# Kernel tuning notes

Hardware: AMD Instinct MI355X
Metric: run time of the kernel (lower is better)

The kernel has to match this reference:

```python
"""Two-layer hybrid bidirectional encoder trunk with parallel head groups (Hymba-style).

Each layer, post-norm with DeepNorm residual scaling and adaLN conditioning:
  h   = x * (1 + scale1(c)) + shift1(c)
  x   = LayerNorm(alpha * x + (1 + gate1(c)) * W_out [A(h) | B(h) | C(h)])
  h   = x * (1 + scale2(c)) + shift2(c)
  x   = LayerNorm(alpha * x + (1 + gate2(c)) * SwiGLU(h))
with one combined input projection h @ W_in whose columns are partitioned among
  A: differential attention, 4 heads, dense bidirectional, swept in 128-query blocks
  B: LongNet dilated sliding-window attention, 6 heads, (window, dilation) in
     {(128,1),(512,4),(2048,16)}, symmetric, keys gathered by stride, branches
     combined by their softmax denominators
  C: windowed grouped-query attention (6 q heads / 2 kv heads), |t-s|<=128,
     learned per-head sink logit, banded 128-blocks
All attention heads use ALiBi (-m_h * |t-s|), slopes from one 16-head geometric set.
Inputs: x (BATCH, SEQ, D_MODEL), c (BATCH, D_MODEL), per-layer weights stacked on DEPTH.
Output: (BATCH, SEQ, D_MODEL).
"""
import math
import jax, jax.numpy as jnp
from jax import lax
import numpy as np

D_MODEL = 1024
BATCH = 8
SEQ = 4096
DEPTH = 2

HEAD_DIM = 64
A_HEADS = 4
A_QK_DIM = HEAD_DIM // 2
B_HEADS = 6
B_PATTERNS = ((128, 1), (512, 4), (2048, 16))
C_HEADS = 6
C_KV_HEADS = 2
C_HALF_WINDOW = 128
C_BLOCK = 128
Q_BLOCK = 128
N_ATTN_HEADS = A_HEADS + B_HEADS + C_HEADS
FFN_HIDDEN = -(-(8 * D_MODEL) // (3 * 256)) * 256
LN_EPS = 1e-5
NEG = -1e30

A_Q = A_HEADS * 2 * A_QK_DIM
A_K = A_HEADS * 2 * A_QK_DIM
A_V = A_HEADS * HEAD_DIM
B_Q = B_HEADS * HEAD_DIM
B_K = B_HEADS * HEAD_DIM
B_V = B_HEADS * HEAD_DIM
C_Q = C_HEADS * HEAD_DIM
C_K = C_KV_HEADS * HEAD_DIM
C_V = C_KV_HEADS * HEAD_DIM
IN_SPLITS = (A_Q, A_K, A_V, B_Q, B_K, B_V, C_Q, C_K, C_V)
IN_WIDTH = A_Q + A_K + A_V + B_Q + B_K + B_V + C_Q + C_K + C_V
VALUE_SLOTS = (2, 5, 8)


def split_points():
    pts, acc = [], 0
    for w in IN_SPLITS[:-1]:
        acc += w
        pts.append(acc)
    return pts


def alibi_slopes():
    s = (2.0 ** (-8.0 * np.arange(1, N_ATTN_HEADS + 1) / N_ATTN_HEADS)).astype(np.float32)
    s_c = jnp.asarray(s[:C_HEADS])
    s_a = jnp.asarray(s[C_HEADS:C_HEADS + A_HEADS])
    s_b = jnp.asarray(s[C_HEADS + A_HEADS:])
    return s_a, s_b, s_c


def layer_norm(x, g, b):
    xf = x.astype(jnp.float32)
    mu = jnp.mean(xf, axis=-1, keepdims=True)
    xc = xf - mu
    var = jnp.mean(xc * xc, axis=-1, keepdims=True)
    return (xc * lax.rsqrt(var + LN_EPS) * g + b).astype(x.dtype)


def rms_norm(x, g):
    xf = x.astype(jnp.float32)
    return xf * lax.rsqrt(jnp.mean(xf * xf, axis=-1, keepdims=True) + LN_EPS) * g


def banded_attention_stats(q, k, v, half, blk, slopes, dist_scale):
    """Symmetric banded attention |i-j| <= half (half <= blk) in blocks of blk queries.
    q: (B,G,R,L,dh); k,v: (B,G,L,dh); slopes: (G,R); ALiBi distance = dist_scale*|i-j|.
    Returns running max m (B,G,R,L), denominator l (B,G,R,L), unnormalised output o (B,G,R,L,dh)."""
    bsz, g, r, L, dh = q.shape
    nb = -(-L // blk)
    lp = nb * blk
    qb = jnp.pad(q, ((0, 0), (0, 0), (0, 0), (0, lp - L), (0, 0))).reshape(bsz, g, r, nb, blk, dh)
    pad = ((0, 0), (0, 0), (blk, lp - L + blk), (0, 0))
    kp = jnp.pad(k, pad)
    vp = jnp.pad(v, pad)

    def band(a):
        return jnp.concatenate(
            [a[:, :, o:o + lp].reshape(bsz, g, nb, blk, dh) for o in (0, blk, 2 * blk)], axis=3)

    kb = band(kp)
    vb = band(vp).astype(jnp.float32)
    s = jnp.einsum('bgrnqd,bgnkd->bgrnqk', qb, kb).astype(jnp.float32) * (dh ** -0.5)
    blk_start = jnp.arange(nb)[:, None] * blk
    qpos = blk_start + jnp.arange(blk)[None]
    kpos = blk_start - blk + jnp.arange(3 * blk)[None]
    dist = jnp.abs(qpos[:, :, None] - kpos[:, None, :])
    valid = (dist <= half) & (kpos >= 0)[:, None, :] & (kpos < L)[:, None, :]
    bias = -slopes.astype(jnp.float32)[:, :, None, None, None] * (dist.astype(jnp.float32) * dist_scale)
    s = jnp.where(valid, s + bias, NEG)
    m = jnp.max(s, axis=-1)
    p = jnp.exp(s - m[..., None])
    l = jnp.sum(p, axis=-1)
    o = jnp.einsum('bgrnqk,bgnkd->bgrnqd', p, vb)
    m = m.reshape(bsz, g, r, lp)[..., :L]
    l = l.reshape(bsz, g, r, lp)[..., :L]
    o = o.reshape(bsz, g, r, lp, dh)[:, :, :, :L]
    return m, l, o


def diff_attention(q, k, v, lam, slopes, subln_g, lambda_init):
    """Dense bidirectional differential attention. q,k: (B,H,T,2,dq); v: (B,H,T,dv)."""
    bsz, h, T, _, dq = q.shape
    dv = v.shape[-1]
    nb = T // Q_BLOCK
    qb = q.reshape(bsz, h, nb, Q_BLOCK, 2, dq).transpose(2, 0, 1, 3, 4, 5)
    vf = v.astype(jnp.float32)
    kpos = jnp.arange(T)
    sl = slopes.astype(jnp.float32)[None, :, None, None, None]

    def block(args):
        qi, i = args
        s = jnp.einsum('bhqmd,bhkmd->bhmqk', qi, k).astype(jnp.float32) * (dq ** -0.5)
        qpos = i * Q_BLOCK + jnp.arange(Q_BLOCK)
        dist = jnp.abs(qpos[:, None] - kpos[None, :]).astype(jnp.float32)
        p = jax.nn.softmax(s - sl * dist, axis=-1)
        w = p[:, :, 0] - lam * p[:, :, 1]
        return jnp.einsum('bhqk,bhkd->bhqd', w, vf)

    o = lax.map(block, (qb, jnp.arange(nb)))
    o = o.transpose(1, 2, 0, 3, 4).reshape(bsz, h, T, dv)
    return rms_norm(o, subln_g) * (1.0 - lambda_init)


def dilated_attention(q, k, v, slopes):
    """LongNet-style symmetric dilated attention. q,k,v: (B,H,T,dh) -> (B,H,T,dh)."""
    bsz, h, T, dh = q.shape
    ms, ls, os_ = [], [], []
    for window, dil in B_PATTERNS:
        half = (window // 2) // dil
        L = T // dil

        def stride(a):
            return a.reshape(bsz, h, L, dil, dh).transpose(0, 1, 3, 2, 4).reshape(bsz, h * dil, L, dh)

        m, l, o = banded_attention_stats(stride(q)[:, :, None], stride(k), stride(v), half, half,
                                         jnp.repeat(slopes, dil)[:, None], float(dil))
        ms.append(m[:, :, 0].reshape(bsz, h, dil, L).transpose(0, 1, 3, 2).reshape(bsz, h, T))
        ls.append(l[:, :, 0].reshape(bsz, h, dil, L).transpose(0, 1, 3, 2).reshape(bsz, h, T))
        os_.append(o[:, :, 0].reshape(bsz, h, dil, L, dh).transpose(0, 1, 3, 2, 4).reshape(bsz, h, T, dh))
    m_all = jnp.stack(ms)
    l_all = jnp.stack(ls)
    o_all = jnp.stack(os_)
    w = jnp.exp(m_all - jnp.max(m_all, axis=0, keepdims=True))
    return jnp.sum(w[..., None] * o_all, axis=0) / jnp.sum(w * l_all, axis=0)[..., None]


def sink_window_gqa(q, k, v, sink, slopes):
    """Windowed GQA with per-head sink logit. q: (B,T,C_Q); k,v: (B,T,C_K) -> (B,T,C_Q)."""
    bsz, T, _ = q.shape
    rep = C_HEADS // C_KV_HEADS
    q = q.reshape(bsz, T, C_KV_HEADS, rep, HEAD_DIM).transpose(0, 2, 3, 1, 4)
    k = k.reshape(bsz, T, C_KV_HEADS, HEAD_DIM).transpose(0, 2, 1, 3)
    v = v.reshape(bsz, T, C_KV_HEADS, HEAD_DIM).transpose(0, 2, 1, 3)
    m, l, o = banded_attention_stats(q, k, v, C_HALF_WINDOW, C_BLOCK,
                                     slopes.reshape(C_KV_HEADS, rep), 1.0)
    sk = sink.astype(jnp.float32).reshape(C_KV_HEADS, rep)[None, :, :, None]
    mx = jnp.maximum(m, sk)
    a = jnp.exp(m - mx)
    out = o * a[..., None] / (l * a + jnp.exp(sk - mx))[..., None]
    return out.transpose(0, 3, 1, 2, 4).reshape(bsz, T, C_HEADS * HEAD_DIM)


def token_mixer(h, w_in, lam, subln_g, sink, w_out, lambda_init):
    bsz, T, _ = h.shape
    proj = h @ w_in
    qa, ka, va, qb, kb, vb, qc, kc, vc = jnp.split(proj, split_points(), axis=-1)
    s_a, s_b, s_c = alibi_slopes()

    qa = qa.reshape(bsz, T, A_HEADS, 2, A_QK_DIM).transpose(0, 2, 1, 3, 4)
    ka = ka.reshape(bsz, T, A_HEADS, 2, A_QK_DIM).transpose(0, 2, 1, 3, 4)
    va = va.reshape(bsz, T, A_HEADS, HEAD_DIM).transpose(0, 2, 1, 3)
    lf = lam.astype(jnp.float32)
    lam_full = jnp.exp(jnp.sum(lf[0] * lf[1])) - jnp.exp(jnp.sum(lf[2] * lf[3])) + lambda_init
    oa = diff_attention(qa, ka, va, lam_full, s_a, subln_g.astype(jnp.float32), lambda_init)
    oa = oa.transpose(0, 2, 1, 3).reshape(bsz, T, A_V)

    def heads(a):
        return a.reshape(bsz, T, B_HEADS, HEAD_DIM).transpose(0, 2, 1, 3)
    ob = dilated_attention(heads(qb), heads(kb), heads(vb), s_b)
    ob = ob.transpose(0, 2, 1, 3).reshape(bsz, T, B_V)

    oc = sink_window_gqa(qc, kc, vc, sink, s_c)

    mixed = jnp.concatenate([oa, ob, oc], axis=-1).astype(h.dtype)
    return mixed @ w_out


def swiglu(h, w_gu, w_down):
    g, u = jnp.split(h @ w_gu, 2, axis=-1)
    return (jax.nn.silu(g) * u) @ w_down


def setup_inputs(seed: int = 0) -> dict:
    key = jax.random.key(seed)
    ks = jax.random.split(key, 13)
    beta = (8 * DEPTH) ** -0.25
    f32 = jnp.float32
    x = jax.random.normal(ks[0], (BATCH, SEQ, D_MODEL), f32)
    c = jax.random.normal(ks[1], (BATCH, D_MODEL), f32)
    w_ada = jax.random.normal(ks[2], (DEPTH, D_MODEL, 6 * D_MODEL), f32) * (0.1 * D_MODEL ** -0.5)
    b_ada = 0.02 * jax.random.normal(ks[3], (DEPTH, 6 * D_MODEL), f32)
    col_scale = np.ones((IN_WIDTH,), np.float32)
    off = 0
    for i, w in enumerate(IN_SPLITS):
        if i in VALUE_SLOTS:
            col_scale[off:off + w] = beta
        off += w
    w_in = jax.random.normal(ks[4], (DEPTH, D_MODEL, IN_WIDTH), f32) * (D_MODEL ** -0.5) * jnp.asarray(col_scale)
    lam = 0.1 * jax.random.normal(ks[5], (DEPTH, 4, A_QK_DIM), f32)
    subln_g = 1.0 + 0.02 * jax.random.normal(ks[6], (DEPTH, HEAD_DIM), f32)
    sink = 0.5 * jax.random.normal(ks[7], (DEPTH, C_HEADS), f32)
    w_out = jax.random.normal(ks[8], (DEPTH, D_MODEL, D_MODEL), f32) * (D_MODEL ** -0.5) * beta
    ln_g = 1.0 + 0.02 * jax.random.normal(ks[9], (DEPTH, 2, D_MODEL), f32)
    ln_b = 0.02 * jax.random.normal(ks[10], (DEPTH, 2, D_MODEL), f32)
    w_gu = jax.random.normal(ks[11], (DEPTH, D_MODEL, 2 * FFN_HIDDEN), f32) * (D_MODEL ** -0.5) * beta
    w_down = jax.random.normal(ks[12], (DEPTH, FFN_HIDDEN, D_MODEL), f32) * (FFN_HIDDEN ** -0.5) * beta
    return {"x": x, "c": c, "w_ada": w_ada, "b_ada": b_ada, "w_in": w_in, "lam": lam,
            "subln_g": subln_g, "sink": sink, "w_out": w_out, "ln_g": ln_g, "ln_b": ln_b,
            "w_gu": w_gu, "w_down": w_down}


def reference(x, c, w_ada, b_ada, w_in, lam, subln_g, sink, w_out, ln_g, ln_b, w_gu, w_down):
    alpha = (2 * DEPTH) ** 0.25
    for layer in range(DEPTH):
        lambda_init = 0.8 - 0.6 * math.exp(-0.3 * layer)
        mod = jax.nn.silu(c) @ w_ada[layer] + b_ada[layer]
        sh1, sc1, g1, sh2, sc2, g2 = [m[:, None, :] for m in jnp.split(mod, 6, axis=-1)]
        h = x * (1.0 + sc1) + sh1
        mix = token_mixer(h, w_in[layer], lam[layer], subln_g[layer], sink[layer], w_out[layer], lambda_init)
        x = layer_norm(alpha * x + (1.0 + g1) * mix, ln_g[layer, 0], ln_b[layer, 0])
        h = x * (1.0 + sc2) + sh2
        x = layer_norm(alpha * x + (1.0 + g2) * swiglu(h, w_gu[layer], w_down[layer]), ln_g[layer, 1], ln_b[layer, 1])
    return x
```

## Files before the change

### kernel.hip

```cpp
#include <hip/hip_runtime.h>
#include <hip/hip_cooperative_groups.h>
#include <cstdio>
#include <cstdint>
#define MK_FUSED 1
namespace pg8 {
#define PG8_LAS __attribute__((address_space(3)))
typedef unsigned short bf16_t;
typedef short bf16x8 __attribute__((ext_vector_type(8)));
typedef float f32x4 __attribute__((ext_vector_type(4)));
typedef unsigned u32x4 __attribute__((ext_vector_type(4)));
constexpr int BM = 256, BK = 64, HALF = 128, HTB = HALF * BK * 2  , STAGE_BYTES = 8 * HTB, NXCD = 8, WGM = 8;

__host__ __device__ __forceinline__ int lds_byte(int r, int c) { const int st = (r >> 4) * 2 + (c >> 5), rr = r & 15, cc = c & 31, ob = rr * 64 + cc * 2; return st * 1024 + (ob ^ (((ob >> 9) & 1) << 5)); }
__host__ __device__ __forceinline__ void stage_rc(int b, int& R, int& C) { const int st = b / 1024, sb = b % 1024, swz = sb ^ (((sb >> 9) & 1) << 5); R = (st >> 1) * 16 + swz / 64; C = (st & 1) * 32 + (swz % 64) / 2; }
__host__ __device__ __forceinline__ int perm32(int rho) { const int n = rho >> 4, i = rho & 15; return 8 * (i >> 2) + 4 * n + (i & 3); }

struct Unit { int pm, pn; };
struct Gemm { const bf16_t* A; const bf16_t* Bt; int M, N, K; };

struct StaticOrder {
    int nM, nN, nwg, G, c;
    __host__ __device__ void init(int M, int N, int G_, int c_) { nM = M / BM; nN = N / BM; nwg = nM * nN; G = G_; c = c_; }
    __host__ __device__ bool next(int i, Unit& u) const {
        const long L = (long)i * G + c; if (L >= nwg) return false;
// ... 347 lines not shown
        const f32x4* gr = (const f32x4*)g + F.lane; const f32x4* br = (const f32x4*)bb + F.lane;
#pragma unroll
        for (int j = 0; j < 4; ++j) { v[j] = v[j] * rstd * gr[64 * j] + br[64 * j]; xr[64 * j] = v[j]; }
        if (H) { const f32x4* sr = (const f32x4*)(sc + (size_t)b * NMOD) + F.lane; const f32x4* hr = (const f32x4*)(sh + (size_t)b * NMOD) + F.lane; u32x2* o8 = (u32x2*)(H + (size_t)m * D) + F.lane;
#pragma unroll
            for (int j = 0; j < 4; ++j) { const f32x4 h = v[j] * (sr[64 * j] + 1.0f) + hr[64 * j]; u32x2 w; w.x = cvtpk(h.x, h.y); w.y = cvtpk(h.z, h.w); o8[64 * j] = w; } }
    }
}

constexpr int VPITCH = 192;
constexpr int STG_BYTES = 32 * VPITCH;
constexpr int WAVE_LDS = STG_BYTES + 256;
constexpr int ACC_OFF = NWAVES * WAVE_LDS;
static_assert(ACC_OFF + 65536 + 2048 <= 131072, "attention LDS map");


template <int DQ>
DI void band_task(const bf16* Qp, const bf16* Kp, const bf16* Vp, int q0, int qstride, int nq, int k0, int kstride, int nkb, int W, float slope2, float scale2,
                  LAS unsigned char* stg, LAS float* scr, float& m_out, float& l_out, f32x16 (&o)[2], const int lane) {
    const int r32 = lane & 31, hi = lane >> 5;
    const bool qvalid = r32 < nq;
    const int qpos = q0 + r32 * qstride;
    const int qrow = qvalid ? qpos : q0;
    bf16x8 qf[DQ / 16];
#pragma unroll
    for (int ks = 0; ks < DQ / 16; ++ks) qf[ks] = *(const bf16x8*)(Qp + (size_t)qrow * NPROJ + ks * 16 + hi * 8);
    float m = NEGBIG, l = 0.f;
#pragma unroll
    for (int r = 0; r < 16; ++r) { o[0][r] = 0.f; o[1][r] = 0.f; }
    const LAS unsigned char* vbase = stg + (4 * hi + ((lane & 15) >> 2)) * VPITCH + ((lane >> 4) & 1) * 32 + (lane & 3) * 8;
    for (int nb = 0; nb < nkb; ++nb) {
        int kn = k0 + (nb * 32 + r32) * kstride; kn = kn < 0 ? 0 : (kn > T - 1 ? T - 1 : kn);
        bf16x8 kf[DQ / 16];
#pragma unroll
        for (int ks = 0; ks < DQ / 16; ++ks) kf[ks] = *(const bf16x8*)(Kp + (size_t)kn * NPROJ + ks * 16 + hi * 8);
#pragma unroll
        for (int i = 0; i < 4; ++i) { const int vr = (lane >> 3) + 8 * i; int vn = k0 + (nb * 32 + vr) * kstride; vn = vn < 0 ? 0 : (vn > T - 1 ? T - 1 : vn);
            const u32x4 v = *(const u32x4*)(Vp + (size_t)vn * NPROJ + (lane & 7) * 8);
            *(LAS u32x4*)(stg + vr * VPITCH + (lane & 7) * 16) = v; }
        asm volatile("" ::: "memory");
        f32x16 p;
#pragma unroll
        for (int r = 0; r < 16; ++r) p[r] = 0.f;
#pragma unroll
        for (int ks = 0; ks < DQ / 16; ++ks) p = __builtin_amdgcn_mfma_f32_32x32x16_bf16(kf[ks], qf[ks], p, 0, 0, 0);
        float mb = NEGBIG;
        const int kb0 = k0 + (nb * 32 + 4 * hi) * kstride;
#pragma unroll
        for (int r = 0; r < 16; ++r) { const int kp = kb0 + ((r & 3) + 8 * (r >> 2)) * kstride; int dist = qpos - kp; dist = dist < 0 ? -dist : dist;
            const bool ok = qvalid && kp >= 0 && kp < T && dist <= W;
            const float s = ok ? p[r] * scale2 - slope2 * (float)dist : NEGBIG; p[r] = s; mb = fmaxf(mb, s); }
        mb = fmaxf(mb, __shfl_xor(mb, 32));
        const float mn = fmaxf(m, mb), alpha = __builtin_amdgcn_exp2f(m - mn); m = mn;
        float ls = 0.f;
#pragma unroll
        for (int r = 0; r < 16; ++r) { const float e = p[r] > -1e29f ? __builtin_amdgcn_exp2f(p[r] - mn) : 0.f; p[r] = e; ls += e; }
        l = l * alpha + ls;
        asm volatile("" ::: "memory"); if (lane < 32) scr[r32] = alpha; asm volatile("" ::: "memory");
#pragma unroll
        for (int g = 0; g < 4; ++g) { const f32x4 a4 = *(const LAS f32x4*)(scr + 8 * g + 4 * hi);
#pragma unroll
            for (int e = 0; e < 4; ++e) { o[0][4 * g + e] *= a4[e]; o[1][4 * g + e] *= a4[e]; } }
        asm volatile("" ::: "memory");
#pragma unroll
        for (int s = 0; s < 2; ++s) {
            u32x4 pw; pw.x = cvtpk(p[8 * s], p[8 * s + 1]); pw.y = cvtpk(p[8 * s + 2], p[8 * s + 3]); pw.z = cvtpk(p[8 * s + 4], p[8 * s + 5]); pw.w = cvtpk(p[8 * s + 6], p[8 * s + 7]);
            const bf16x8 pa = __builtin_bit_cast(bf16x8, pw);
#pragma unroll
            for (int d0 = 0; d0 < 2; ++d0) {
                const v4i16_t lo = __builtin_amdgcn_ds_read_tr16_b64_v4i16((LAS v4i16_t*)(vbase + s * 16 * VPITCH + d0 * 64));
                const v4i16_t hh = __builtin_amdgcn_ds_read_tr16_b64_v4i16((LAS v4i16_t*)(vbase + s * 16 * VPITCH + 8 * VPITCH + d0 * 64));
                const bf16x8 vf = __builtin_shufflevector(lo, hh, 0, 1, 2, 3, 4, 5, 6, 7);
                o[d0] = __builtin_amdgcn_mfma_f32_32x32x16_bf16(pa, vf, o[d0], 0, 0, 0);
            }
        }
        asm volatile("" ::: "memory");
    }
    m_out = m; l_out = l;
}
DI void bcast_rows(LAS float* scr, float v, float (&out)[16], const int lane) {
    const int hi = lane >> 5;
    asm volatile("" ::: "memory"); if (lane < 32) scr[lane] = v; asm volatile("" ::: "memory");
#pragma unroll
    for (int g = 0; g < 4; ++g) { const f32x4 a4 = *(const LAS f32x4*)(scr + 8 * g + 4 * hi);
#pragma unroll
        for (int e = 0; e < 4; ++e) out[4 * g + e] = a4[e]; }
    asm volatile("" ::: "memory");
}
DI void store_o_tile(const f32x16 (&o)[2], bf16* MIXb  , int row0, int rstride, int col0, LAS unsigned char* stg, const int lane) {
    const int r32 = lane & 31, hi = lane >> 5;
    constexpr int OP = 144;
    asm volatile("" ::: "memory");
#pragma unroll
    for (int d0 = 0; d0 < 2; ++d0)
#pragma unroll
        for (int r = 0; r < 16; ++r) *(LAS unsigned short*)(stg + crow(r, hi) * OP + (d0 * 32 + r32) * 2) = (unsigned short)f2bf(o[d0][r]);
    asm volatile("" ::: "memory");
#pragma unroll
    for (int i = 0; i < 4; ++i) { const int row = (lane >> 3) + 8 * i; const u32x4 v = *(const LAS u32x4*)(stg + row * OP + (lane & 7) * 16);
        *(u32x4*)(MIXb + (size_t)(row0 + row * rstride) * D + col0 + (lane & 7) * 8) = v; }
    asm volatile("" ::: "memory");
}

constexpr int AK_OFF = ACC_OFF, AKB = 64 * 128, AV_OFF = AK_OFF + 2 * AKB, AVP = 192, AVB = 64 * AVP;
static_assert(AV_OFF + 2 * AVB <= 131072, "attention A LDS map");
constexpr float ATHR = 8.0f;
DI float max3f(float a, float b, float c) { return fmaxf(fmaxf(a, b), c); }
DI void attnA_unit(Frame& F, int layer, int b, int h, int qb, float lam_full, float omli, LAS unsigned char* stg, LAS float* scr) {
    const int lane = F.lane, r32 = lane & 31, hi = lane >> 5, tid = F.tid;
    const bf16* base = F.PROJ + (size_t)b * T * NPROJ;
    const float slope2 = slope_of(6 + h) * LOG2E;
    const int Q0 = qb * 256, qw0 = Q0 + F.wave * 32, q_lane = qw0 + r32;
    bf16x8 qf[2][2];
#pragma unroll
    for (int st = 0; st < 2; ++st)
#pragma unroll
        for (int ks = 0; ks < 2; ++ks) qf[st][ks] = *(const bf16x8*)(base + (size_t)q_lane * NPROJ + QA + h * 64 + st * 32 + ks * 16 + hi * 8);
    float brho[16];
#pragma unroll
    for (int r = 0; r < 16; ++r) brho[r] = slope2 * (float)crow(r, hi);
    float m[2] = {0.f, 0.f}, l[2] = {0.f, 0.f};
    f32x16 o[2][2];
// ... 89 lines not shown
    }
    float l0 = l[0] + __shfl_xor(l[0], 32), l1 = l[1] + __shfl_xor(l[1], 32);
    float f0[16], f1[16];
    bcast_rows(scr, 1.0f / l0, f0, lane); bcast_rows(scr, lam_full / l1, f1, lane);
    const float g0 = F.subln_g[layer * 64 + r32] * omli, g1 = F.subln_g[layer * 64 + 32 + r32] * omli;
#pragma unroll
    for (int r = 0; r < 16; ++r) {
        const float a = o[0][0][r] * f0[r] - o[1][0][r] * f1[r], c = o[0][1][r] * f0[r] - o[1][1][r] * f1[r];
        float ss = a * a + c * c;
        ss += __shfl_xor(ss, 1); ss += __shfl_xor(ss, 2); ss += __shfl_xor(ss, 4); ss += __shfl_xor(ss, 8); ss += __shfl_xor(ss, 16);
        const float rs = 1.0f / sqrtf(ss * (1.0f / 64.0f) + LN_EPS);
        o[0][0][r] = a * rs * g0; o[0][1][r] = c * rs * g1;
    }
    store_o_tile(o[0], F.MIX + (size_t)b * T * D, qw0, 1, OA + h * 64, stg, lane);
}
DI void attnC_task(Frame& F, int layer, int b, int hq, int q0, LAS unsigned char* stg, LAS float* scr) {
    const bf16* base = F.PROJ + (size_t)b * T * NPROJ; const int kvh = hq / 3;
    const float slope2 = slope_of(hq) * LOG2E, scale2 = 1.0f;
    f32x16 o[2]; float m, l;
    band_task<64>(base + QC + hq * 64, base + KC + kvh * 64, base + VC + kvh * 64, q0, 1, 32, q0 - 128, 1, 9, 128, slope2, scale2, stg, scr, m, l, o, F.lane);
    l += __shfl_xor(l, 32);
    const float sk2 = F.sink[layer * 6 + hq] * LOG2E, mx = fmaxf(m, sk2), a = __builtin_amdgcn_exp2f(m - mx);
    const float f = a / (l * a + __builtin_amdgcn_exp2f(sk2 - mx));
    float fr[16]; bcast_rows(scr, f, fr, F.lane);
#pragma unroll
    for (int r = 0; r < 16; ++r) { o[0][r] *= fr[r]; o[1][r] *= fr[r]; }
    store_o_tile(o, F.MIX + (size_t)b * T * D, q0, 1, OC + hq * 64, stg, F.lane);
}
template <int PS>
DI void attnB_pass(Frame& F, const bf16* Qp, const bf16* Kp, const bf16* Vp, bf16* MIXb, int colo, int p0, float slope2, float scale2, LAS unsigned char* stg, LAS float* scr) {
    constexpr int dil = PS == 0 ? 16 : (PS == 1 ? 4 : 1), ntask = PS == 0 ? 16 : 8, nq = PS == 0 ? 16 : 32;
    LAS float* accO = (LAS float*)(F.lds + ACC_OFF); LAS float* accM = accO + 256 * 64; LAS float* accL = accM + 256;
    const int lane = F.lane, r32 = lane & 31, hi = lane >> 5;
#pragma unroll 1
    for (int t = F.wave; t < ntask; t += NWAVES) {
        int qfirst;
        if (PS == 0) qfirst = p0 + t; else if (PS == 1) qfirst = p0 + (t & 3) + 128 * (t >> 2); else qfirst = p0 + 32 * t;
        f32x16 o[2]; float m, l;
        band_task<64>(Qp, Kp, Vp, qfirst, dil, nq, qfirst - 64 * dil, dil, 5, 64 * dil, slope2, scale2, stg, scr, m, l, o, F.lane);
        l += __shfl_xor(l, 32);
        const int rowloc0 = qfirst - p0;
        const int qloc = rowloc0 + r32 * dil;
        float fo = 0.f, ft = 1.f, mn = m, ln = l;
        if (PS > 0) { const float mo = accM[qloc], lo = accL[qloc]; mn = fmaxf(mo, m); fo = __builtin_amdgcn_exp2f(mo - mn); ft = __builtin_amdgcn_exp2f(m - mn); ln = lo * fo + l * ft; }
        if (PS == 2) { const float inv = 1.0f / ln; fo *= inv; ft *= inv; }
        else if (lane < nq) { accM[qloc] = mn; accL[qloc] = ln; }
        if (PS == 0) {
#pragma unroll
            for (int r = 0; r < 8; ++r) { LAS float* ap = accO + (rowloc0 + crow(r, hi) * dil) * 64 + r32; ap[0] = o[0][r]; ap[32] = o[1][r]; }
        } else {
            float fo_r[16], ft_r[16];
            bcast_rows(scr, fo, fo_r, F.lane); bcast_rows(scr, ft, ft_r, F.lane);
#pragma unroll
            for (int r = 0; r < 16; ++r) { LAS float* ap = accO + (rowloc0 + crow(r, hi) * dil) * 64 + r32;
// ... 10 lines not shown
    const float slope2 = slope_of(10 + hb) * LOG2E, scale2 = 1.0f;
    __syncthreads();
    attnB_pass<0>(F, Qp, Kp, Vp, MIXb, OB + hb * 64, p0, slope2, scale2, stg, scr);
    __syncthreads();
    attnB_pass<1>(F, Qp, Kp, Vp, MIXb, OB + hb * 64, p0, slope2, scale2, stg, scr);
    __syncthreads();
    attnB_pass<2>(F, Qp, Kp, Vp, MIXb, OB + hb * 64, p0, slope2, scale2, stg, scr);
}
DI void attn_phase(Frame& F, int layer) {
    LAS unsigned char* stg = F.lds + F.wave * WAVE_LDS; LAS float* scr = (LAS float*)(stg + STG_BYTES);
    const float* lam = F.lam + layer * 128;
    float d1 = F.lane < 32 ? lam[F.lane] * lam[32 + F.lane] : 0.f, d2 = F.lane < 32 ? lam[64 + F.lane] * lam[96 + F.lane] : 0.f;
    d1 = wave_sum(d1); d2 = wave_sum(d2);
    const float lambda_init = 0.8f - 0.6f * __expf(-0.3f * (float)layer);
    const float lam_full = __expf(d1) - __expf(d2) + lambda_init, omli = 1.0f - lambda_init;
    constexpr int NU_A = BATCH * 4 * (T / 256), NU_C = BATCH * (T / 256), NU_B = BATCH * 6 * (T / 256);
    for (int u = blockIdx.x; u < NU_A + NU_C + NU_B; u += F.G) {
        { int t_ = threadIdx.x; asm volatile("" : "+v"(t_)); F.tid = t_; F.lane = t_ & 63; }
#ifndef ATTSEL
#define ATTSEL 7
#endif
        if (u < NU_A) { if (ATTSEL & 1) { const int b = u / 64, h = (u / 16) & 3, qb = u & 15; attnA_unit(F, layer, b, h, qb, lam_full, omli, stg, scr); } }
        else if (u < NU_A + NU_C) { if (ATTSEL & 2) { const int uc = u - NU_A, b = uc / 16, qb = uc & 15;
#pragma unroll 1
            for (int hq = 0; hq < 6; ++hq) attnC_task(F, layer, b, hq, qb * 256 + F.wave * 32, stg, scr); } }
        else if (ATTSEL & 4) { const int ub = u - NU_A - NU_C, b = ub / 96, hb = (ub / 16) % 6, pb = ub & 15; attnB_unit(F, b, hb, pb * 256, stg, scr); }
    }
}

struct Args { const float* in[13]; float* out; unsigned char* ws; int ph_lo, ph_hi; };
__global__ void __launch_bounds__(NWAVES * 64, 2) fwd(Args args) {
    extern __shared__ __attribute__((aligned(16))) unsigned char lds[];
    Frame F;
    F.lds = (LAS unsigned char*)lds;
    F.tid = threadIdx.x; F.lane = F.tid & 63; F.wave = __builtin_amdgcn_readfirstlane(F.tid >> 6); F.G = gridDim.x;
    F.x = args.in[0]; F.c = args.in[1]; F.w_ada = args.in[2]; F.b_ada = args.in[3]; F.w_in = args.in[4]; F.lam = args.in[5]; F.subln_g = args.in[6];
    F.sink = args.in[7]; F.w_out = args.in[8]; F.ln_g = args.in[9]; F.ln_b = args.in[10]; F.w_gu = args.in[11]; F.w_down = args.in[12];
    F.out = args.out; F.ws = args.ws;
    F.mod = (float*)(args.ws + WS_MOD); F.H = (bf16*)(args.ws + WS_H); F.PROJ = (bf16*)(args.ws + WS_PROJ); F.MIX = (bf16*)(args.ws + WS_MIX); F.ACT = (bf16*)(args.ws + WS_ACT);
    cg::grid_group grid = cg::this_grid();
    const int lo = args.ph_lo, hi = args.ph_hi;
    const float alpha = 1.4142135623730951f;
#ifndef PHMASK
#define PHMASK 0x1ff
#endif
#define IN(k) (lo <= (k) && (k) < hi)
#define INM(bit, k) (((PHMASK >> (bit)) & 1) && IN(k))
#define RELANE() do { int t_ = threadIdx.x; asm volatile("" : "+v"(t_)); F.tid = t_; F.lane = t_ & 63; } while (0)
#define SEAM(k) do { if (IN(k) && IN((k) + 1)) grid.sync(); } while (0)
    if (INM(0, 0)) { RELANE(); p0_phase(F); } SEAM(0);
    if (INM(1, 1)) { RELANE(); row_mod_phase(F, F.x, F.mod + 1 * D, F.mod + 0 * D, F.H); } SEAM(1);
#pragma unroll 1
    for (int layer = 0; layer < DEPTH; ++layer) {
        const int pb = 2 + 7 * layer;
        const float* modl = F.mod + (size_t)layer * BATCH * NMOD;
        if (INM(2, pb + 0)) {
            pg8::Gemm g{F.H, wptr(F, layer, WO_IN), M, NPROJ, D}; pg8::StaticOrder S; S.init(M, NPROJ, F.G, (int)blockIdx.x);
            pg8::EpiProj E{F.PROJ, NPROJ};
            pg8::gemm_phase<pg8::EpiProj, pg8::StaticOrder, true, true>(F.lds, g, S, E);
        } SEAM(pb + 0);
        if (INM(3, pb + 1)) { RELANE(); attn_phase(F, layer); } SEAM(pb + 1);
        if (INM(4, pb + 2)) {
            pg8::Gemm g{F.MIX, wptr(F, layer, WO_OUT), M, D, D}; pg8::StaticOrder S; S.init(M, D, F.G, (int)blockIdx.x);
            pg8::EpiResid E{layer == 0 ? F.x : F.out, F.out, modl + 2 * D, alpha};
            pg8::gemm_phase<pg8::EpiResid, pg8::StaticOrder, true, true>(F.lds, g, S, E);
        } SEAM(pb + 2);
        if (INM(5, pb + 3)) { RELANE(); row_ln_phase(F, F.out, F.ln_g + (size_t)(layer * 2 + 0) * D, F.ln_b + (size_t)(layer * 2 + 0) * D, modl + 4 * D, modl + 3 * D, F.H); } SEAM(pb + 3);
        if (INM(6, pb + 4)) {
            pg8::Gemm g{F.H, wptr(F, layer, WO_GU), M, NGU, D}; pg8::StaticOrder S; S.init(M, NGU, F.G, (int)blockIdx.x);
            pg8::EpiSwiGLU E{F.ACT, FF};
            pg8::gemm_phase<pg8::EpiSwiGLU, pg8::StaticOrder, true, true>(F.lds, g, S, E);
        } SEAM(pb + 4);
        if (INM(7, pb + 5)) {
            pg8::Gemm g{F.ACT, wptr(F, layer, WO_DN), M, D, FF}; pg8::StaticOrder S; S.init(M, D, F.G, (int)blockIdx.x);
            pg8::EpiResid E{F.out, F.out, modl + 5 * D, alpha};
            pg8::gemm_phase<pg8::EpiResid, pg8::StaticOrder, true, true>(F.lds, g, S, E);
        } SEAM(pb + 5);
        if (INM(8, pb + 6)) { const bool last = layer == DEPTH - 1; const float* modn = modl + (size_t)BATCH * NMOD;
            RELANE(); row_ln_phase(F, F.out, F.ln_g + (size_t)(layer * 2 + 1) * D, F.ln_b + (size_t)(layer * 2 + 1) * D, modn + 1 * D, modn + 0 * D, last ? (bf16*)nullptr : F.H); }
        SEAM(pb + 6);
    }
#undef IN
#undef SEAM
}

#ifndef MK_FUSED
#define MK_FUSED 0
#endif
extern "C" void kernel_launch(void* const* d_in, const int* in_sizes, int n_in, void* d_out, int out_size, void* d_ws, size_t ws_size, hipStream_t stream) {
    static int grid = 0;
    if (grid == 0) {
        if (n_in != 13 || in_sizes[0] != M * D || out_size != M * D || ws_size < WS_END) { fprintf(stderr, "kernel_launch: unexpected shapes (n_in %d, in0 %d, out %d, ws %zu)\n", n_in, n_in > 0 ? in_sizes[0] : -1, out_size, ws_size); grid = -1; return; }
        int dev = 0, cus = 0, per_cu = 0;
        if (hipGetDevice(&dev) != hipSuccess || hipDeviceGetAttribute(&cus, hipDeviceAttributeMultiprocessorCount, dev) != hipSuccess) { grid = -1; return; }
        if (hipFuncSetAttribute((const void*)fwd, hipFuncAttributeMaxDynamicSharedMemorySize, LDS_BYTES) != hipSuccess) { fprintf(stderr, "kernel_launch: hipFuncSetAttribute failed\n"); grid = -1; return; }
        if (hipOccupancyMaxActiveBlocksPerMultiprocessor(&per_cu, (const void*)fwd, NWAVES * 64, LDS_BYTES) != hipSuccess || per_cu < 1) { fprintf(stderr, "kernel_launch: occupancy query says %d blocks per CU\n", per_cu); per_cu = 1; }
        (void)hipGetLastError();
        grid = cus;
    }
    if (grid < 0) return;
    Args a{};
    for (int i = 0; i < 13; ++i) a.in[i] = (const float*)d_in[i];
    a.out = (float*)d_out; a.ws = (unsigned char*)d_ws;
#if MK_FUSED
    a.ph_lo = 0; a.ph_hi = N_PHASES;
    void* kargs[] = {&a};
    hipError_t e = hipLaunchCooperativeKernel((const void*)fwd, dim3(grid), dim3(NWAVES * 64), kargs, LDS_BYTES, stream);
    if (e != hipSuccess) fprintf(stderr, "kernel_launch: cooperative launch failed: %s (grid %d)\n", hipGetErrorString(e), grid);
#else
    for (int p = 0; p < N_PHASES; ++p) { a.ph_lo = p; a.ph_hi = p + 1; hipLaunchKernelGGL(fwd, dim3(grid), dim3(NWAVES * 64), LDS_BYTES, stream, a); }
#endif
}
```

Measured before the change: 3.639 ms.

## Add hierarchical XCD barrier, restructure banded attention with lazy max and prefetch

New measurement: 3.038 ms. 1.2x faster.

```diff
diff --git a/kernel.hip b/kernel.hip
--- a/kernel.hip
+++ b/kernel.hip
@@ -3,6 +3,7 @@
 #include <cstdio>
 #include <cstdint>
 #define MK_FUSED 1
+
 namespace pg8 {
 #define PG8_LAS __attribute__((address_space(3)))
 typedef unsigned short bf16_t;
@@ -385,69 +386,199 @@
 constexpr int ACC_OFF = NWAVES * WAVE_LDS;
 static_assert(ACC_OFF + 65536 + 2048 <= 131072, "attention LDS map");
 
-
-template <int DQ>
-DI void band_task(const bf16* Qp, const bf16* Kp, const bf16* Vp, int q0, int qstride, int nq, int k0, int kstride, int nkb, int W, float slope2, float scale2,
-                  LAS unsigned char* stg, LAS float* scr, float& m_out, float& l_out, f32x16 (&o)[2], const int lane) {
-    const int r32 = lane & 31, hi = lane >> 5;
-    const bool qvalid = r32 < nq;
-    const int qpos = q0 + r32 * qstride;
-    const int qrow = qvalid ? qpos : q0;
-    bf16x8 qf[DQ / 16];
-#pragma unroll
-    for (int ks = 0; ks < DQ / 16; ++ks) qf[ks] = *(const bf16x8*)(Qp + (size_t)qrow * NPROJ + ks * 16 + hi * 8);
-    float m = NEGBIG, l = 0.f;
-#pragma unroll
-    for (int r = 0; r < 16; ++r) { o[0][r] = 0.f; o[1][r] = 0.f; }
-    const LAS unsigned char* vbase = stg + (4 * hi + ((lane & 15) >> 2)) * VPITCH + ((lane >> 4) & 1) * 32 + (lane & 3) * 8;
-    for (int nb = 0; nb < nkb; ++nb) {
-        int kn = k0 + (nb * 32 + r32) * kstride; kn = kn < 0 ? 0 : (kn > T - 1 ? T - 1 : kn);
-        bf16x8 kf[DQ / 16];
-#pragma unroll
-        for (int ks = 0; ks < DQ / 16; ++ks) kf[ks] = *(const bf16x8*)(Kp + (size_t)kn * NPROJ + ks * 16 + hi * 8);
-#pragma unroll
-        for (int i = 0; i < 4; ++i) { const int vr = (lane >> 3) + 8 * i; int vn = k0 + (nb * 32 + vr) * kstride; vn = vn < 0 ? 0 : (vn > T - 1 ? T - 1 : vn);
-            const u32x4 v = *(const u32x4*)(Vp + (size_t)vn * NPROJ + (lane & 7) * 8);
-            *(LAS u32x4*)(stg + vr * VPITCH + (lane & 7) * 16) = v; }
-        asm volatile("" ::: "memory");
-        f32x16 p;
-#pragma unroll
-        for (int r = 0; r < 16; ++r) p[r] = 0.f;
-#pragma unroll
-        for (int ks = 0; ks < DQ / 16; ++ks) p = __builtin_amdgcn_mfma_f32_32x32x16_bf16(kf[ks], qf[ks], p, 0, 0, 0);
-        float mb = NEGBIG;
-        const int kb0 = k0 + (nb * 32 + 4 * hi) * kstride;
-#pragma unroll
-        for (int r = 0; r < 16; ++r) { const int kp = kb0 + ((r & 3) + 8 * (r >> 2)) * kstride; int dist = qpos - kp; dist = dist < 0 ? -dist : dist;
-            const bool ok = qvalid && kp >= 0 && kp < T && dist <= W;
-            const float s = ok ? p[r] * scale2 - slope2 * (float)dist : NEGBIG; p[r] = s; mb = fmaxf(mb, s); }
-        mb = fmaxf(mb, __shfl_xor(mb, 32));
-        const float mn = fmaxf(m, mb), alpha = __builtin_amdgcn_exp2f(m - mn); m = mn;
+#define GAS __attribute__((address_space(1)))
+#define XB_TMO      128
+#define XB_XCNT(j)  (256  + 64 * (j))
+#define XB_XSUB(j)  (1280 + 64 * (j))
+#define XB_XGEN(j)  (2304 + 64 * (j))
+#define XB_TOP      3328
+#define XB_TOPGEN   3392
+#define XCD_BAR_WORDS 3456
+#define XB_SPIN_CAP (1u << 18)
+
+__device__ __forceinline__ unsigned xb_ld(unsigned* p)              { return __hip_atomic_load(p, __ATOMIC_RELAXED, __HIP_MEMORY_SCOPE_AGENT); }
+__device__ __forceinline__ unsigned xb_add(unsigned* p, unsigned v) { return __hip_atomic_fetch_add(p, v, __ATOMIC_RELAXED, __HIP_MEMORY_SCOPE_AGENT); }
+__device__ __forceinline__ unsigned xb_xcc_id() { return (unsigned)__builtin_amdgcn_s_getreg((3 << 11) | 20) & 0xFu; }
+#define XB_SPIN(cond, bar) do { unsigned _sp = 0; while (cond) { __builtin_amdgcn_s_sleep(1); \
+    if ((++_sp & 255u) == 0u) { if (xb_ld(&(bar)[XB_TMO])) break; if (_sp > XB_SPIN_CAP) { atomicAdd(&(bar)[XB_TMO], 1u); break; } } } } while (0)
+
+struct XcdBarrier {
+    unsigned* bar; unsigned x;
+    volatile LAS unsigned* st;
+};
+
+__device__ __forceinline__ XcdBarrier xcd_barrier_post(unsigned* bar, volatile LAS unsigned* st) {
+    XcdBarrier b; b.bar = bar; b.x = xb_xcc_id(); b.st = st;
+    if (threadIdx.x == 0) (void)xb_add(&bar[XB_XCNT(b.x)], 1u);
+    return b;
+}
+__device__ __forceinline__ void xcd_barrier_complete(unsigned* bar, unsigned x, unsigned& nloc, unsigned& nx) {
+    const unsigned G = gridDim.x * gridDim.y * gridDim.z;
+    unsigned sum, cnt, mine, sp = 0u;
+    for (;;) {
+        sum = 0u; cnt = 0u; mine = 0u;
+#pragma unroll
+        for (unsigned j = 0; j < 16; ++j) { const unsigned c = xb_ld(&bar[XB_XCNT(j)]); sum += c; cnt += (c > 0u) ? 1u : 0u; mine = (j == x) ? c : mine; }
+        if (sum == G) break;
+        __builtin_amdgcn_s_sleep(1);
+        if ((++sp & 255u) == 0u) { if (xb_ld(&bar[XB_TMO])) break; if (sp > XB_SPIN_CAP) { atomicAdd(&bar[XB_TMO], 1u); break; } }
+    }
+    nloc = mine > 0u ? mine : 1u; nx = cnt > 0u ? cnt : 1u;
+}
+
+__device__ __forceinline__ void xcd_barrier(const XcdBarrier& b) {
+    asm volatile("s_waitcnt vmcnt(0)" ::: "memory");
+    __syncthreads();
+    if (threadIdx.x == 0) {
+        unsigned* bar = b.bar;
+        __builtin_amdgcn_s_waitcnt(0);
+        unsigned nloc = b.st[0], nx = b.st[1];
+        if (nloc == 0u) { xcd_barrier_complete(bar, b.x, nloc, nx); b.st[0] = nloc; b.st[1] = nx; }
+        const unsigned old = xb_add(&bar[XB_XSUB(b.x)], 1u);
+        const unsigned gen = old / nloc;
+        if (old + 1u == (gen + 1u) * nloc) {
+            __builtin_amdgcn_fence(__ATOMIC_RELEASE, "agent");
+            asm volatile("s_waitcnt vmcnt(0)" ::: "memory");
+            const unsigned og = xb_add(&bar[XB_TOP], 1u);
+            const unsigned tg = og / nx;
+            if (og + 1u == (tg + 1u) * nx) xb_add(&bar[XB_TOPGEN], 1u);
+            else XB_SPIN(xb_ld(&bar[XB_TOPGEN]) == tg, bar);
+            __builtin_amdgcn_fence(__ATOMIC_ACQUIRE, "agent");
+            xb_add(&bar[XB_XGEN(b.x)], 1u);
+            asm volatile("s_waitcnt vmcnt(0)" ::: "memory");
+        } else {
+            XB_SPIN(xb_ld(&bar[XB_XGEN(b.x)]) == gen, bar);
+            __builtin_amdgcn_fence(__ATOMIC_ACQUIRE, "agent");
+            asm volatile("s_waitcnt vmcnt(0)" ::: "memory");
+        }
+    }
+    __syncthreads();
+}
+#ifndef REP_A
+#define REP_A 1
+#endif
+#ifndef REP_B
+#define REP_B 1
+#endif
+#ifndef REP_C
+#define REP_C 1
+#endif
+
+DI float max3f(float a, float b, float c) { return fmaxf(fmaxf(a, b), c); }
+constexpr float ATHR = 8.0f;
+DI void bcast_rows(LAS float* scr, float v, float (&out)[16], const int lane);
+template <int NH>
+DI void band_block(const bf16x8 (&kf)[4], const bf16x8 (&qf)[NH][4], const int rel, const int Widx, const bool inr, const int kp0, const int dil, const float (&sl)[NH], const float (&rho)[16],
+                   float (&m)[NH], float (&l)[NH], bool (&mset)[NH], f32x16 (&o)[NH][2], const LAS unsigned char* vbase, LAS float* scr, const int lane) {
+    const int r32 = lane & 31;
+#pragma unroll
+    for (int hd = 0; hd < NH; ++hd) {
+        __builtin_amdgcn_sched_barrier(0);
+        f32x16 acc;
+        if (inr && rel != 0) {
+            const float bs = -sl[hd] * fabsf((float)(rel - r32)) - m[hd], sg = rel < 0 ? sl[hd] : -sl[hd];
+#pragma unroll
+            for (int r = 0; r < 16; ++r) acc[r] = __builtin_fmaf(sg, rho[r], bs);
+        } else {
+#pragma unroll
+            for (int r = 0; r < 16; ++r) acc[r] = 0.f;
+        }
+#pragma unroll
+        for (int ks = 0; ks < 4; ++ks) acc = __builtin_amdgcn_mfma_f32_32x32x16_bf16(kf[ks], qf[hd][ks], acc, 0, 0, 0);
+        if (inr) {
+            if (rel == 0) {
+#pragma unroll
+                for (int r = 0; r < 16; ++r) acc[r] = acc[r] - sl[hd] * fabsf((float)r32 - rho[r]) - m[hd];
+            } else if (rel == -Widx) {
+#pragma unroll
+                for (int r = 0; r < 16; ++r) acc[r] = rho[r] >= (float)r32 ? acc[r] : NEGBIG;
+            } else if (rel == Widx) {
+#pragma unroll
+                for (int r = 0; r < 16; ++r) acc[r] = rho[r] <= (float)r32 ? acc[r] : NEGBIG;
+            }
+        } else {
+#pragma unroll
+            for (int r = 0; r < 16; ++r) { const int kp = kp0 + (int)rho[r] * dil; const float di = fabsf((float)(r32 - rel) - rho[r]);
+                acc[r] = (kp >= 0 && kp < T && di <= (float)Widx) ? acc[r] - sl[hd] * di - m[hd] : NEGBIG; }
+        }
+        float mt = max3f(acc[0], acc[1], acc[2]);
+#pragma unroll
+        for (int r = 3; r < 15; r += 2) mt = max3f(mt, acc[r], acc[r + 1]);
+        mt = fmaxf(mt, acc[15]);
+        mt = fmaxf(mt, __shfl_xor(mt, 32));
+        const bool nonempty = mt > -1e29f;
+        if (__any((!mset[hd] && nonempty) || mt > ATHR)) {
+            const float d = !mset[hd] ? (nonempty ? mt : 0.f) : fmaxf(mt, 0.f), f = !mset[hd] ? 1.0f : __builtin_amdgcn_exp2f(-d);
+            mset[hd] = mset[hd] || nonempty;
+            m[hd] += d; l[hd] *= f;
+            float fr[16]; bcast_rows(scr, f, fr, lane);
+#pragma unroll
+            for (int r = 0; r < 16; ++r) { o[hd][0][r] *= fr[r]; o[hd][1][r] *= fr[r]; acc[r] -= d; }
+        }
         float ls = 0.f;
 #pragma unroll
-        for (int r = 0; r < 16; ++r) { const float e = p[r] > -1e29f ? __builtin_amdgcn_exp2f(p[r] - mn) : 0.f; p[r] = e; ls += e; }
-        l = l * alpha + ls;
-        asm volatile("" ::: "memory"); if (lane < 32) scr[r32] = alpha; asm volatile("" ::: "memory");
-#pragma unroll
-        for (int g = 0; g < 4; ++g) { const f32x4 a4 = *(const LAS f32x4*)(scr + 8 * g + 4 * hi);
-#pragma unroll
-            for (int e = 0; e < 4; ++e) { o[0][4 * g + e] *= a4[e]; o[1][4 * g + e] *= a4[e]; } }
-        asm volatile("" ::: "memory");
+        for (int r = 0; r < 16; ++r) { acc[r] = __builtin_amdgcn_exp2f(acc[r]); ls += acc[r]; }
+        l[hd] += ls;
 #pragma unroll
         for (int s = 0; s < 2; ++s) {
-            u32x4 pw; pw.x = cvtpk(p[8 * s], p[8 * s + 1]); pw.y = cvtpk(p[8 * s + 2], p[8 * s + 3]); pw.z = cvtpk(p[8 * s + 4], p[8 * s + 5]); pw.w = cvtpk(p[8 * s + 6], p[8 * s + 7]);
+            u32x4 pw; pw.x = cvtpk(acc[8 * s], acc[8 * s + 1]); pw.y = cvtpk(acc[8 * s + 2], acc[8 * s + 3]); pw.z = cvtpk(acc[8 * s + 4], acc[8 * s + 5]); pw.w = cvtpk(acc[8 * s + 6], acc[8 * s + 7]);
             const bf16x8 pa = __builtin_bit_cast(bf16x8, pw);
 #pragma unroll
             for (int d0 = 0; d0 < 2; ++d0) {
                 const v4i16_t lo = __builtin_amdgcn_ds_read_tr16_b64_v4i16((LAS v4i16_t*)(vbase + s * 16 * VPITCH + d0 * 64));
                 const v4i16_t hh = __builtin_amdgcn_ds_read_tr16_b64_v4i16((LAS v4i16_t*)(vbase + s * 16 * VPITCH + 8 * VPITCH + d0 * 64));
                 const bf16x8 vf = __builtin_shufflevector(lo, hh, 0, 1, 2, 3, 4, 5, 6, 7);
-                o[d0] = __builtin_amdgcn_mfma_f32_32x32x16_bf16(pa, vf, o[d0], 0, 0, 0);
+                o[hd][d0] = __builtin_amdgcn_mfma_f32_32x32x16_bf16(pa, vf, o[hd][d0], 0, 0, 0);
             }
         }
+    }
+}
+template <int NH>
+DI void band_task2(const bf16* Qp, const bf16* Kp, const bf16* Vp, int qpos0, int dil, int Widx, int nq, const float (&sl)[NH]  ,
+                   LAS unsigned char* stg, LAS float* scr, float (&m)[NH], float (&l)[NH], f32x16 (&o)[NH][2], const int lane) {
+    const int r32 = lane & 31, hi = lane >> 5;
+    int qrow = qpos0 + r32 * dil; qrow = qrow > T - 1 ? T - 1 : qrow;
+    bf16x8 qf[NH][4];
+#pragma unroll
+    for (int hd = 0; hd < NH; ++hd)
+#pragma unroll
+        for (int ks = 0; ks < 4; ++ks) qf[hd][ks] = *(const bf16x8*)(Qp + (size_t)qrow * NPROJ + hd * 64 + ks * 16 + hi * 8);
+    float rho[16];
+#pragma unroll
+    for (int r = 0; r < 16; ++r) rho[r] = (float)crow(r, hi);
+    bool mset[NH];
+#pragma unroll
+    for (int hd = 0; hd < NH; ++hd) { m[hd] = 0.f; l[hd] = 0.f; mset[hd] = false;
+#pragma unroll
+        for (int r = 0; r < 16; ++r) { o[hd][0][r] = 0.f; o[hd][1][r] = 0.f; } }
+    const LAS unsigned char* vbase = stg + (4 * hi + ((lane & 15) >> 2)) * VPITCH + ((lane >> 4) & 1) * 32 + (lane & 3) * 8;
+    const int nblk = 2 * (Widx / 32) + 1;
+    int nb_lo = 0, nb_hi = nblk;
+    while (nb_lo < nblk && qpos0 + (-Widx + 32 * nb_lo + 31) * dil < 0) ++nb_lo;
+    while (nb_hi > nb_lo && qpos0 + (-Widx + 32 * (nb_hi - 1)) * dil >= T) --nb_hi;
+    bf16x8 kf[4], kfn[4]; u32x4 vv[4], vvn[4];
+#define BT_LOAD(KF, VV, nbx) do { const int kp0_ = qpos0 + (-Widx + 32 * (nbx)) * dil; int kn_ = kp0_ + r32 * dil; kn_ = kn_ < 0 ? 0 : (kn_ > T - 1 ? T - 1 : kn_); \
+        _Pragma("unroll") for (int ks = 0; ks < 4; ++ks) KF[ks] = *(const bf16x8*)(Kp + (size_t)kn_ * NPROJ + ks * 16 + hi * 8); \
+        _Pragma("unroll") for (int i = 0; i < 4; ++i) { int vn_ = kp0_ + ((lane >> 3) + 8 * i) * dil; vn_ = vn_ < 0 ? 0 : (vn_ > T - 1 ? T - 1 : vn_); \
+            VV[i] = *(const u32x4*)(Vp + (size_t)vn_ * NPROJ + (lane & 7) * 8); } } while (0)
+    if (nb_lo < nb_hi) BT_LOAD(kfn, vvn, nb_lo);
+    for (int nb = nb_lo; nb < nb_hi; ++nb) {
+#pragma unroll
+        for (int ks = 0; ks < 4; ++ks) kf[ks] = kfn[ks];
+#pragma unroll
+        for (int i = 0; i < 4; ++i) vv[i] = vvn[i];
+        if (nb + 1 < nb_hi) BT_LOAD(kfn, vvn, nb + 1);
         asm volatile("" ::: "memory");
-    }
-    m_out = m; l_out = l;
+#pragma unroll
+        for (int i = 0; i < 4; ++i) *(LAS u32x4*)(stg + ((lane >> 3) + 8 * i) * VPITCH + (lane & 7) * 16) = vv[i];
+        asm volatile("" ::: "memory");
+        const int rel = -Widx + 32 * nb, kp0 = qpos0 + rel * dil;
+        const bool inr = kp0 >= 0 && kp0 + 31 * dil < T;
+        band_block<NH>(kf, qf, rel, Widx, inr, kp0, dil, sl, rho, m, l, mset, o, vbase, scr, lane);
+        asm volatile("" ::: "memory");
+    }
+#undef BT_LOAD
+    (void)nq;
 }
 DI void bcast_rows(LAS float* scr, float v, float (&out)[16], const int lane) {
     const int hi = lane >> 5;
@@ -475,8 +606,6 @@
 
 constexpr int AK_OFF = ACC_OFF, AKB = 64 * 128, AV_OFF = AK_OFF + 2 * AKB, AVP = 192, AVB = 64 * AVP;
 static_assert(AV_OFF + 2 * AVB <= 131072, "attention A LDS map");
-constexpr float ATHR = 8.0f;
-DI float max3f(float a, float b, float c) { return fmaxf(fmaxf(a, b), c); }
 DI void attnA_unit(Frame& F, int layer, int b, int h, int qb, float lam_full, float omli, LAS unsigned char* stg, LAS float* scr) {
     const int lane = F.lane, r32 = lane & 31, hi = lane >> 5, tid = F.tid;
     const bf16* base = F.PROJ + (size_t)b * T * NPROJ;
@@ -596,18 +725,64 @@
     }
     store_o_tile(o[0], F.MIX + (size_t)b * T * D, qw0, 1, OA + h * 64, stg, lane);
 }
-DI void attnC_task(Frame& F, int layer, int b, int hq, int q0, LAS unsigned char* stg, LAS float* scr) {
-    const bf16* base = F.PROJ + (size_t)b * T * NPROJ; const int kvh = hq / 3;
-    const float slope2 = slope_of(hq) * LOG2E, scale2 = 1.0f;
-    f32x16 o[2]; float m, l;
-    band_task<64>(base + QC + hq * 64, base + KC + kvh * 64, base + VC + kvh * 64, q0, 1, 32, q0 - 128, 1, 9, 128, slope2, scale2, stg, scr, m, l, o, F.lane);
-    l += __shfl_xor(l, 32);
-    const float sk2 = F.sink[layer * 6 + hq] * LOG2E, mx = fmaxf(m, sk2), a = __builtin_amdgcn_exp2f(m - mx);
-    const float f = a / (l * a + __builtin_amdgcn_exp2f(sk2 - mx));
-    float fr[16]; bcast_rows(scr, f, fr, F.lane);
-#pragma unroll
-    for (int r = 0; r < 16; ++r) { o[0][r] *= fr[r]; o[1][r] *= fr[r]; }
-    store_o_tile(o, F.MIX + (size_t)b * T * D, q0, 1, OC + hq * 64, stg, F.lane);
+DI void attnC_unit(Frame& F, int layer, int b, int hq, int qb, LAS unsigned char* stg, LAS float* scr) {
+    const int kvh = hq / 3;
+    const int lane = F.lane, r32 = lane & 31, hi = lane >> 5, tid = F.tid;
+    const bf16* base = F.PROJ + (size_t)b * T * NPROJ;
+    const int Q0 = qb * 256, qw0 = Q0 + F.wave * 32, q_lane = qw0 + r32;
+    bf16x8 qf[1][4];
+#pragma unroll
+    for (int hd = 0; hd < 1; ++hd)
+#pragma unroll
+        for (int ks = 0; ks < 4; ++ks) qf[hd][ks] = *(const bf16x8*)(base + (size_t)q_lane * NPROJ + QC + (hq + hd) * 64 + ks * 16 + hi * 8);
+    float rho[16], sl[1], m[1], l[1]; bool mset[1]; f32x16 o[1][2];
+#pragma unroll
+    for (int r = 0; r < 16; ++r) rho[r] = (float)crow(r, hi);
+#pragma unroll
+    for (int hd = 0; hd < 1; ++hd) { sl[hd] = slope_of(hq + hd) * LOG2E; m[hd] = 0.f; l[hd] = 0.f; mset[hd] = false;
+#pragma unroll
+        for (int r = 0; r < 16; ++r) { o[hd][0][r] = 0.f; o[hd][1][r] = 0.f; } }
+    const int srow = tid >> 3, sch = tid & 7;
+    const bf16* kg = base + (size_t)srow * NPROJ + KC + kvh * 64 + sch * 8;
+    const bf16* vg = base + (size_t)srow * NPROJ + VC + kvh * 64 + sch * 8;
+    LAS unsigned char* kw = F.lds + AK_OFF + srow * 128 + ((sch ^ (srow & 7)) << 4);
+    LAS unsigned char* vw = F.lds + AV_OFF + srow * AVP + sch * 16;
+    int koff[4];
+#pragma unroll
+    for (int ks = 0; ks < 4; ++ks) koff[ks] = AK_OFF + r32 * 128 + (((ks * 2 + hi) ^ (r32 & 7)) << 4);
+    const int voff = AV_OFF + (4 * hi + ((lane & 15) >> 2)) * AVP + ((lane >> 4) & 1) * 32 + (lane & 3) * 8;
+    const int t_lo = 4 * qb - 2 < 0 ? 0 : 4 * qb - 2, t_hi = 4 * qb + 6 > T / 64 ? T / 64 : 4 * qb + 6, ntc = t_hi - t_lo;
+    u32x4 kr, vr;
+    kr = *(const u32x4*)(kg + (size_t)t_lo * 64 * NPROJ); vr = *(const u32x4*)(vg + (size_t)t_lo * 64 * NPROJ);
+    __syncthreads();
+    *(LAS u32x4*)kw = kr; *(LAS u32x4*)vw = vr;
+    __syncthreads();
+#pragma unroll 1
+    for (int i = 0; i < ntc; ++i) {
+        const int t = t_lo + i, buf = i & 1;
+        if (i + 1 < ntc) { kr = *(const u32x4*)(kg + (size_t)(t + 1) * 64 * NPROJ); vr = *(const u32x4*)(vg + (size_t)(t + 1) * 64 * NPROJ); }
+#pragma unroll 1
+        for (int kb = 0; kb < 2; ++kb) {
+            const int rel = t * 64 + kb * 32 - qw0;
+            if (rel < -128 || rel > 128) continue;
+            bf16x8 kf[4];
+#pragma unroll
+            for (int ks = 0; ks < 4; ++ks) kf[ks] = *(const LAS bf16x8*)(F.lds + koff[ks] + buf * AKB + kb * 4096);
+            band_block<1>(kf, qf, rel, 128, true, 0, 1, sl, rho, m, l, mset, o, F.lds + voff + buf * AVB + kb * 32 * AVP, scr, lane);
+        }
+        if (i + 1 < ntc) { *(LAS u32x4*)(kw + (buf ^ 1) * AKB) = kr; *(LAS u32x4*)(vw + (buf ^ 1) * AVB) = vr; }
+        __syncthreads();
+    }
+#pragma unroll
+    for (int hd = 0; hd < 1; ++hd) {
+        const float lt = l[hd] + __shfl_xor(l[hd], 32);
+        const float sk2 = F.sink[layer * 6 + hq + hd] * LOG2E, mx = fmaxf(m[hd], sk2), a = __builtin_amdgcn_exp2f(m[hd] - mx);
+        const float f = a / (lt * a + __builtin_amdgcn_exp2f(sk2 - mx));
+        float fr[16]; bcast_rows(scr, f, fr, lane);
+#pragma unroll
+        for (int r = 0; r < 16; ++r) { o[hd][0][r] *= fr[r]; o[hd][1][r] *= fr[r]; }
+        store_o_tile(o[hd], F.MIX + (size_t)b * T * D, qw0, 1, OC + (hq + hd) * 64, stg, lane);
+    }
 }
 template <int PS>
 DI void attnB_pass(Frame& F, const bf16* Qp, const bf16* Kp, const bf16* Vp, bf16* MIXb, int colo, int p0, float slope2, float scale2, LAS unsigned char* stg, LAS float* scr) {
@@ -618,8 +793,9 @@
     for (int t = F.wave; t < ntask; t += NWAVES) {
         int qfirst;
         if (PS == 0) qfirst = p0 + t; else if (PS == 1) qfirst = p0 + (t & 3) + 128 * (t >> 2); else qfirst = p0 + 32 * t;
-        f32x16 o[2]; float m, l;
-        band_task<64>(Qp, Kp, Vp, qfirst, dil, nq, qfirst - 64 * dil, dil, 5, 64 * dil, slope2, scale2, stg, scr, m, l, o, F.lane);
+        f32x16 o1[1][2]; float m1[1], l1[1]; const float sl1[1] = {slope2 * (float)dil};
+        band_task2<1>(Qp, Kp, Vp, qfirst, dil, 64, nq, sl1, stg, scr, m1, l1, o1, F.lane);
+        f32x16 (&o)[2] = o1[0]; const float m = m1[0]; float l = l1[0];
         l += __shfl_xor(l, 32);
         const int rowloc0 = qfirst - p0;
         const int qloc = rowloc0 + r32 * dil;
@@ -660,19 +836,24 @@
     d1 = wave_sum(d1); d2 = wave_sum(d2);
     const float lambda_init = 0.8f - 0.6f * __expf(-0.3f * (float)layer);
     const float lam_full = __expf(d1) - __expf(d2) + lambda_init, omli = 1.0f - lambda_init;
-    constexpr int NU_A = BATCH * 4 * (T / 256), NU_C = BATCH * (T / 256), NU_B = BATCH * 6 * (T / 256);
+    constexpr int NU_A = BATCH * 4 * (T / 256), NU_C = BATCH * 6 * (T / 256), NU_B = BATCH * 6 * (T / 256);
     for (int u = blockIdx.x; u < NU_A + NU_C + NU_B; u += F.G) {
         { int t_ = threadIdx.x; asm volatile("" : "+v"(t_)); F.tid = t_; F.lane = t_ & 63; }
 #ifndef ATTSEL
 #define ATTSEL 7
 #endif
-        if (u < NU_A) { if (ATTSEL & 1) { const int b = u / 64, h = (u / 16) & 3, qb = u & 15; attnA_unit(F, layer, b, h, qb, lam_full, omli, stg, scr); } }
-        else if (u < NU_A + NU_C) { if (ATTSEL & 2) { const int uc = u - NU_A, b = uc / 16, qb = uc & 15;
-#pragma unroll 1
-            for (int hq = 0; hq < 6; ++hq) attnC_task(F, layer, b, hq, qb * 256 + F.wave * 32, stg, scr); } }
-        else if (ATTSEL & 4) { const int ub = u - NU_A - NU_C, b = ub / 96, hb = (ub / 16) % 6, pb = ub & 15; attnB_unit(F, b, hb, pb * 256, stg, scr); }
-    }
-}
+        if (u < NU_A) { if (ATTSEL & 1) { const int b = u / 64, h = (u / 16) & 3, qb = u & 15; for (int rep = 0; rep < REP_A; ++rep) attnA_unit(F, layer, b, h, qb, lam_full, omli, stg, scr); } }
+        else if (u < NU_A + NU_C) { if (ATTSEL & 2) { const int uc = u - NU_A, b = uc / 96, hq = (uc / 16) % 6, qb = uc & 15;
+            for (int rep = 0; rep < REP_C; ++rep) attnC_unit(F, layer, b, hq, qb, stg, scr); } }
+        else if (ATTSEL & 4) { const int ub = u - NU_A - NU_C, b = ub / 96, hb = (ub / 16) % 6, pb = ub & 15; for (int rep = 0; rep < REP_B; ++rep) attnB_unit(F, b, hb, pb * 256, stg, scr); }
+    }
+}
+#ifndef REP_G1
+#define REP_G1 1
+#endif
+#ifndef REP_G3
+#define REP_G3 1
+#endif
 
 struct Args { const float* in[13]; float* out; unsigned char* ws; int ph_lo, ph_hi; };
 __global__ void __launch_bounds__(NWAVES * 64, 2) fwd(Args args) {
@@ -685,6 +866,10 @@
     F.out = args.out; F.ws = args.ws;
     F.mod = (float*)(args.ws + WS_MOD); F.H = (bf16*)(args.ws + WS_H); F.PROJ = (bf16*)(args.ws + WS_PROJ); F.MIX = (bf16*)(args.ws + WS_MIX); F.ACT = (bf16*)(args.ws + WS_ACT);
     cg::grid_group grid = cg::this_grid();
+    volatile LAS unsigned* MISC = (volatile LAS unsigned*)(F.lds + LDS_BYTES - 256);
+    if (F.tid < 64) MISC[F.tid] = 0u;
+    __syncthreads();
+    const XcdBarrier bar = xcd_barrier_post((unsigned*)(args.ws + WS_CTL), MISC + 8);
     const int lo = args.ph_lo, hi = args.ph_hi;
     const float alpha = 1.4142135623730951f;
 #ifndef PHMASK
@@ -693,7 +878,7 @@
 #define IN(k) (lo <= (k) && (k) < hi)
 #define INM(bit, k) (((PHMASK >> (bit)) & 1) && IN(k))
 #define RELANE() do { int t_ = threadIdx.x; asm volatile("" : "+v"(t_)); F.tid = t_; F.lane = t_ & 63; } while (0)
-#define SEAM(k) do { if (IN(k) && IN((k) + 1)) grid.sync(); } while (0)
+#define SEAM(k) do { if (IN(k) && IN((k) + 1)) { if ((k) == 0) grid.sync(); else xcd_barrier(bar); } } while (0)
     if (INM(0, 0)) { RELANE(); p0_phase(F); } SEAM(0);
     if (INM(1, 1)) { RELANE(); row_mod_phase(F, F.x, F.mod + 1 * D, F.mod + 0 * D, F.H); } SEAM(1);
 #pragma unroll 1
@@ -703,7 +888,7 @@
         if (INM(2, pb + 0)) {
             pg8::Gemm g{F.H, wptr(F, layer, WO_IN), M, NPROJ, D}; pg8::StaticOrder S; S.init(M, NPROJ, F.G, (int)blockIdx.x);
             pg8::EpiProj E{F.PROJ, NPROJ};
-            pg8::gemm_phase<pg8::EpiProj, pg8::StaticOrder, true, true>(F.lds, g, S, E);
+            for (int rep = 0; rep < REP_G1; ++rep) pg8::gemm_phase<pg8::EpiProj, pg8::StaticOrder, true, true>(F.lds, g, S, E);
         } SEAM(pb + 0);
         if (INM(3, pb + 1)) { RELANE(); attn_phase(F, layer); } SEAM(pb + 1);
         if (INM(4, pb + 2)) {
@@ -715,7 +900,7 @@
         if (INM(6, pb + 4)) {
             pg8::Gemm g{F.H, wptr(F, layer, WO_GU), M, NGU, D}; pg8::StaticOrder S; S.init(M, NGU, F.G, (int)blockIdx.x);
             pg8::EpiSwiGLU E{F.ACT, FF};
-            pg8::gemm_phase<pg8::EpiSwiGLU, pg8::StaticOrder, true, true>(F.lds, g, S, E);
+            for (int rep = 0; rep < REP_G3; ++rep) pg8::gemm_phase<pg8::EpiSwiGLU, pg8::StaticOrder, true, true>(F.lds, g, S, E);
         } SEAM(pb + 4);
         if (INM(7, pb + 5)) {
             pg8::Gemm g{F.ACT, wptr(F, layer, WO_DN), M, D, FF}; pg8::StaticOrder S; S.init(M, D, F.G, (int)blockIdx.x);
@@ -745,6 +930,7 @@
         grid = cus;
     }
     if (grid < 0) return;
+    if (hipMemsetAsync((char*)d_ws + WS_CTL, 0, 16384, stream) != hipSuccess) { fprintf(stderr, "kernel_launch: memset failed\n"); return; }
     Args a{};
     for (int i = 0; i < 13; ++i) a.in[i] = (const float*)d_in[i];
     a.out = (float*)d_out; a.ws = (unsigned char*)d_ws;
```
